# Optimization experiments

Hardware: AMD Instinct MI355X
Metric: run time of the kernel (lower is better)

The kernel has to match this reference:

```python
"""Hybrid streaming encoder trunk: one inference step for two request groups sharing the same weights.

Each of the DEPTH layers is
  h  = RMSNorm_pre(x)
  P  = h @ w_in   (single combined input projection; columns split among conv-mixer, RWKV-7 and the two branch gates)
  A  = short gated conv branch : B * conv3_causal(C * xin) -> w_conv_out (D_MODEL wide)
  Bb = RWKV-7 time mixing branch (token shift, data-dependent decay, generalized delta rule state) -> w_rwkv_out
  m  = sigmoid(gate_A) * A + sigmoid(gate_B) * Bb ;  x += RMSNorm_post(m @ w_o)
  x += RMSNorm_post(SwiGLU(RMSNorm_pre(x)))

Inputs:
  x_prompt    (BATCH, SEQ, D_MODEL)             first chunks of new streams (positions 0..SEQ-1, no history)
  x_sample    (DEC_BATCH, DEC_SEQ, D_MODEL)     next frames of running streams (positions PAST_LEN..)
  state_conv  (DEPTH, DEC_BATCH, CONV_W-1, D_CONV)      last two conv inputs (C * xin) per layer
  state_shift (DEPTH, DEC_BATCH, RWKV_COLS)             last projected RWKV row (token-shift buffer)
  state_wkv   (DEPTH, DEC_BATCH, N_HEADS, HEAD_SIZE, HEAD_SIZE)  RWKV-7 matrix state S[value, key]
  followed by the per-layer weights (leading DEPTH axis).
Returns the tuple
  (y_prompt     (BATCH, SEQ, D_MODEL),
   y_sample     (DEC_BATCH, DEC_SEQ, D_MODEL),
   conv_prompt  (DEPTH, BATCH, CONV_W-1, D_CONV),
   shift_prompt (DEPTH, BATCH, RWKV_COLS),
   wkv_prompt   (DEPTH, BATCH, N_HEADS, HEAD_SIZE, HEAD_SIZE),
   conv_sample  (DEPTH, DEC_BATCH, CONV_W-1, D_CONV),
   shift_sample (DEPTH, DEC_BATCH, RWKV_COLS),
   wkv_sample   (DEPTH, DEC_BATCH, N_HEADS, HEAD_SIZE, HEAD_SIZE))
"""
import jax, jax.numpy as jnp
from jax import lax

D_MODEL = 1024
BATCH = 1
SEQ = 16384
DEPTH = 2
DEC_BATCH = 32
DEC_SEQ = 64

D_CONV = D_MODEL // 2
CONV_W = 3
D_RWKV = D_MODEL // 2
HEAD_SIZE = 64
N_HEADS = D_RWKV // HEAD_SIZE
D_DECAY_LORA = 64
D_AAA_LORA = 64
D_GATE_LORA = 128
LN_X_EPS = 64e-5
D_FF = ((8 * D_MODEL // 3 + 255) // 256) * 256
RMS_EPS = 1e-6

OFF_CONV_X = 0
OFF_CONV_B = D_CONV
OFF_CONV_C = 2 * D_CONV
OFF_RWKV = 3 * D_CONV
RWKV_COLS = 3 * D_RWKV + D_DECAY_LORA + D_AAA_LORA + D_GATE_LORA
OFF_GATE = OFF_RWKV + RWKV_COLS
IN_COLS = OFF_GATE + 2 * D_MODEL
R_R = 0
R_K = D_RWKV
R_V = 2 * D_RWKV
R_W = 3 * D_RWKV
R_A = R_W + D_DECAY_LORA
R_G = R_A + D_AAA_LORA


def _rms_norm(x, g):
    xf = x.astype(jnp.float32)
    y = xf * lax.rsqrt(jnp.mean(xf * xf, axis=-1, keepdims=True) + RMS_EPS)
    return (y * g.astype(jnp.float32)).astype(x.dtype)


def _wkv_scan(s0, r, w, k, v, a, b):
    """Per-token RWKV-7 recurrence. r,w,k,v,a,b: (B,T,H,N) f32; s0: (B,H,N,N) with S[b,h,value,key].
    S_t = S_{t-1} diag(w_t) + (S_{t-1} a_t) b_t^T + v_t k_t^T ;  y_t = S_t r_t"""
    def step(s, inp):
        r_t, w_t, k_t, v_t, a_t, b_t = inp
        sa = jnp.einsum('bhij,bhj->bhi', s, a_t)
        s = s * w_t[:, :, None, :] + sa[..., None] * b_t[:, :, None, :] + v_t[..., None] * k_t[:, :, None, :]
        y = jnp.einsum('bhij,bhj->bhi', s, r_t)
        return s, y
    xs = tuple(jnp.moveaxis(t, 1, 0) for t in (r, w, k, v, a, b))
    s_fin, ys = lax.scan(step, s0, xs)
    return jnp.moveaxis(ys, 0, 1), s_fin


def _mixer(h, conv_state, shift_state, wkv_state, p):
    bsz, t_len, _ = h.shape
    proj = jnp.einsum('btd,dc->btc', h, p["w_in"])

    xin = proj[..., OFF_CONV_X:OFF_CONV_X + D_CONV]
    bg = proj[..., OFF_CONV_B:OFF_CONV_B + D_CONV]
    cg = proj[..., OFF_CONV_C:OFF_CONV_C + D_CONV]
    u = cg * xin
    u_pad = jnp.concatenate([conv_state.astype(u.dtype), u], axis=1)
    cw = p["conv_w"]
    y_conv = cw[0] * u_pad[:, 0:t_len] + cw[1] * u_pad[:, 1:t_len + 1] + cw[2] * u_pad[:, 2:t_len + 2]
    new_conv = u_pad[:, -(CONV_W - 1):]
    branch_a = jnp.einsum('btc,cd->btd', bg * y_conv, p["w_conv_out"])

    pr = proj[..., OFF_RWKV:OFF_RWKV + RWKV_COLS]
    prev = jnp.concatenate([shift_state.astype(pr.dtype)[:, None], pr[:, :-1]], axis=1)
    ps = pr + (prev - pr) * p["mu_shift"]
    new_shift = pr[:, -1]
    r = ps[..., R_R:R_R + D_RWKV]
    k = ps[..., R_K:R_K + D_RWKV]
    v = ps[..., R_V:R_V + D_RWKV]
    wl = ps[..., R_W:R_W + D_DECAY_LORA]
    al = ps[..., R_A:R_A + D_AAA_LORA]
    gl = ps[..., R_G:R_G + D_GATE_LORA]

    w_raw = (p["w_decay0"] + jnp.tanh(wl) @ p["w_decay2"]).astype(jnp.float32)
    w_raw = -jax.nn.softplus(-w_raw) - 0.5
    decay = jnp.exp(-jnp.exp(w_raw))
    a = jax.nn.sigmoid((p["a0"] + al @ p["a2"]).astype(jnp.float32))
    g = jax.nn.sigmoid(gl) @ p["g2"]

    hs = (bsz, t_len, N_HEADS, HEAD_SIZE)
    rf = r.astype(jnp.float32).reshape(hs)
    vf = v.astype(jnp.float32).reshape(hs)
    kf = k.astype(jnp.float32)
    kk = (kf * p["k_k"].astype(jnp.float32)).reshape(hs)
    kk = kk / jnp.maximum(jnp.sqrt(jnp.sum(kk * kk, axis=-1, keepdims=True)), 1e-12)
    kf = (kf * (1.0 + (a - 1.0) * p["k_a"].astype(jnp.float32))).reshape(hs)
    a_h = a.reshape(hs)
    y, s_fin = _wkv_scan(wkv_state.astype(jnp.float32), rf, decay.reshape(hs), kf, vf, -kk, kk * a_h)

    mu = jnp.mean(y, axis=-1, keepdims=True)
    var = jnp.mean(jnp.square(y - mu), axis=-1, keepdims=True)
    yn = ((y - mu) * lax.rsqrt(var + LN_X_EPS)).reshape(bsz, t_len, D_RWKV)
    yn = yn * p["ln_x_w"].astype(jnp.float32) + p["ln_x_b"].astype(jnp.float32)
    bonus = jnp.sum(rf * kf * p["r_k"].astype(jnp.float32), axis=-1, keepdims=True) * vf
    y_r = (yn + bonus.reshape(bsz, t_len, D_RWKV)).astype(h.dtype)
    branch_b = jnp.einsum('btc,cd->btd', y_r * g, p["w_rwkv_out"])

    gates = jax.nn.sigmoid(proj[..., OFF_GATE:OFF_GATE + 2 * D_MODEL])
    merged = gates[..., :D_MODEL] * branch_a + gates[..., D_MODEL:] * branch_b
    out = jnp.einsum('btd,de->bte', merged, p["w_o"])
    return out, new_conv, new_shift, s_fin


def _layer(x, conv_state, shift_state, wkv_state, p):
    m, new_conv, new_shift, new_wkv = _mixer(_rms_norm(x, p["norm_mix_pre"]), conv_state, shift_state, wkv_state, p)
    x = x + _rms_norm(m, p["norm_mix_post"])
    h = _rms_norm(x, p["norm_ffn_pre"])
    up = jnp.einsum('btd,df->btf', h, p["w_ffn_up"])
    f = jnp.einsum('btf,fd->btd', jax.nn.silu(up[..., :D_FF]) * up[..., D_FF:], p["w_ffn_down"])
    x = x + _rms_norm(f, p["norm_ffn_post"])
    return x, new_conv.astype(x.dtype), new_shift.astype(x.dtype), new_wkv.astype(x.dtype)


def setup_inputs(seed: int = 0) -> dict:
    key = jax.random.key(seed)
    ks = jax.random.split(key, 32)
    nrm = lambda i, shape, s: jax.random.normal(ks[i], shape, jnp.float32) * s
    L = DEPTH
    return {
        "x_prompt": nrm(0, (BATCH, SEQ, D_MODEL), 1.0),
        "x_sample": nrm(1, (DEC_BATCH, DEC_SEQ, D_MODEL), 1.0),
        "state_conv": nrm(2, (L, DEC_BATCH, CONV_W - 1, D_CONV), 1.0),
        "state_shift": nrm(3, (L, DEC_BATCH, RWKV_COLS), 1.0),
        "state_wkv": nrm(4, (L, DEC_BATCH, N_HEADS, HEAD_SIZE, HEAD_SIZE), 0.3),
        "norm_mix_pre": 1.0 + nrm(5, (L, D_MODEL), 0.05),
        "norm_mix_post": 1.0 + nrm(6, (L, D_MODEL), 0.05),
        "w_in": nrm(7, (L, D_MODEL, IN_COLS), D_MODEL ** -0.5),
        "mu_shift": jax.random.uniform(ks[8], (L, RWKV_COLS), jnp.float32, 0.1, 0.9),
        "conv_w": nrm(9, (L, CONV_W, D_CONV), CONV_W ** -0.5),
        "w_decay0": nrm(10, (L, D_RWKV), 0.5) - 0.5,
        "w_decay2": nrm(11, (L, D_DECAY_LORA, D_RWKV), 0.1),
        "a0": nrm(12, (L, D_RWKV), 0.1),
        "a2": nrm(13, (L, D_AAA_LORA, D_RWKV), 0.5 * D_AAA_LORA ** -0.5),
        "g2": nrm(14, (L, D_GATE_LORA, D_RWKV), D_GATE_LORA ** -0.5),
        "k_k": 0.85 + nrm(15, (L, D_RWKV), 0.05),
        "k_a": 1.0 + nrm(16, (L, D_RWKV), 0.05),
        "r_k": nrm(17, (L, N_HEADS, HEAD_SIZE), 0.1),
        "ln_x_w": 1.0 + nrm(18, (L, D_RWKV), 0.05),
        "ln_x_b": nrm(19, (L, D_RWKV), 0.01),
        "w_conv_out": nrm(20, (L, D_CONV, D_MODEL), D_CONV ** -0.5),
        "w_rwkv_out": nrm(21, (L, D_RWKV, D_MODEL), D_RWKV ** -0.5),
        "w_o": nrm(22, (L, D_MODEL, D_MODEL), D_MODEL ** -0.5),
        "norm_ffn_pre": 1.0 + nrm(23, (L, D_MODEL), 0.05),
        "norm_ffn_post": 1.0 + nrm(24, (L, D_MODEL), 0.05),
        "w_ffn_up": nrm(25, (L, D_MODEL, 2 * D_FF), D_MODEL ** -0.5),
        "w_ffn_down": nrm(26, (L, D_FF, D_MODEL), D_FF ** -0.5),
    }


def reference(x_prompt, x_sample, state_conv, state_shift, state_wkv,
              norm_mix_pre, norm_mix_post, w_in, mu_shift, conv_w,
              w_decay0, w_decay2, a0, a2, g2, k_k, k_a, r_k, ln_x_w, ln_x_b,
              w_conv_out, w_rwkv_out, w_o, norm_ffn_pre, norm_ffn_post,
              w_ffn_up, w_ffn_down):
    dt = x_prompt.dtype
    xp, xs = x_prompt, x_sample
    conv_p, shift_p, wkv_p, conv_s, shift_s, wkv_s = [], [], [], [], [], []
    for l in range(DEPTH):
        p = dict(norm_mix_pre=norm_mix_pre[l], norm_mix_post=norm_mix_post[l], w_in=w_in[l],
                 mu_shift=mu_shift[l], conv_w=conv_w[l], w_decay0=w_decay0[l], w_decay2=w_decay2[l],
                 a0=a0[l], a2=a2[l], g2=g2[l], k_k=k_k[l], k_a=k_a[l], r_k=r_k[l],
                 ln_x_w=ln_x_w[l], ln_x_b=ln_x_b[l], w_conv_out=w_conv_out[l],
                 w_rwkv_out=w_rwkv_out[l], w_o=w_o[l], norm_ffn_pre=norm_ffn_pre[l],
                 norm_ffn_post=norm_ffn_post[l], w_ffn_up=w_ffn_up[l], w_ffn_down=w_ffn_down[l])
        xp, c1, s1, k1 = _layer(xp,
                                jnp.zeros((BATCH, CONV_W - 1, D_CONV), dt),
                                jnp.zeros((BATCH, RWKV_COLS), dt),
                                jnp.zeros((BATCH, N_HEADS, HEAD_SIZE, HEAD_SIZE), dt), p)
        xs, c2, s2, k2 = _layer(xs, state_conv[l], state_shift[l], state_wkv[l], p)
        conv_p.append(c1); shift_p.append(s1); wkv_p.append(k1)
        conv_s.append(c2); shift_s.append(s2); wkv_s.append(k2)
    return (xp, xs,
            jnp.stack(conv_p, 0), jnp.stack(shift_p, 0), jnp.stack(wkv_p, 0),
            jnp.stack(conv_s, 0), jnp.stack(shift_s, 0), jnp.stack(wkv_s, 0))
```

## Files before the change

### kernel.hip

```cpp
#include <hip/hip_runtime.h>
#include <cstdio>
#include <cstdint>

#ifndef REP_MASK
#define REP_MASK 0
#endif
#ifndef MK_PER_PHASE
#define MK_PER_PHASE 0
#endif

namespace pg8 {
#define PG8_LAS __attribute__((address_space(3)))
typedef unsigned short bf16_t;
typedef short bf16x8 __attribute__((ext_vector_type(8)));
typedef float f32x4 __attribute__((ext_vector_type(4)));
typedef float f32x2 __attribute__((ext_vector_type(2)));
typedef unsigned u32x4 __attribute__((ext_vector_type(4)));
constexpr int BM = 256, BK = 64, HALF = 128, HTB = HALF * BK * 2, STAGE_BYTES = 8 * HTB, NXCD = 8, WGM = 8;

__host__ __device__ __forceinline__ int lds_byte(int r, int c) { const int st = (r >> 4) * 2 + (c >> 5), rr = r & 15, cc = c & 31, ob = rr * 64 + cc * 2; return st * 1024 + (ob ^ (((ob >> 9) & 1) << 5)); }
__host__ __device__ __forceinline__ void stage_rc(int b, int& R, int& C) { const int st = b / 1024, sb = b % 1024, swz = sb ^ (((sb >> 9) & 1) << 5); R = (st >> 1) * 16 + swz / 64; C = (st & 1) * 32 + (swz % 64) / 2; }
__host__ __device__ __forceinline__ int perm32(int rho) { const int n = rho >> 4, i = rho & 15; return 8 * (i >> 2) + 4 * n + (i & 3); }

struct Unit { int pm, pn; };
// ... 21 lines not shown
    __device__ __forceinline__ void operator()(const f32x4 (&acc)[2][2][4][2], const Unit& u, int wr, int wc, int fr, int fq) const {
        const int row0 = u.pm * BM + wr * 64 + fr, col0 = u.pn * BM + wc * 32 + 4 * fq;
#pragma unroll
        for (int ai = 0; ai < 2; ++ai)
#pragma unroll
            for (int m = 0; m < 4; ++m) { float* rowp = C + (size_t)(row0 + ai * HALF + m * 16) * ldc + col0;
#pragma unroll
                for (int bj = 0; bj < 2; ++bj)
#pragma unroll
                    for (int n = 0; n < 2; ++n) *(f32x4*)(rowp + bj * HALF + n * 16) = acc[ai][bj][m][n]; }
    }
};
template <int MODE> struct EpiBf {
    static constexpr bool PERM = true;
    bf16_t* O0; int ld0; bf16_t* O1; int ld1; int split;
    __device__ __forceinline__ void operator()(const f32x4 (&acc)[2][2][4][2], const Unit& u, int wr, int wc, int fr, int fq) const {
        const int row0 = u.pm * BM + wr * 64 + fr; int colt = u.pn * BM; bf16_t* base = O0; int ldc = ld0;
        if (MODE == 0 && colt >= split) { base = O1; ldc = ld1; colt -= split; }
        const int col0 = colt + wc * 32 + 8 * fq;
#pragma unroll
        for (int ai = 0; ai < 2; ++ai)
#pragma unroll
            for (int m = 0; m < 4; ++m) { bf16_t* rowp = base + (size_t)(row0 + ai * HALF + m * 16) * ldc + col0;
#pragma unroll
                for (int bj = 0; bj < 2; ++bj) { f32x4 v0 = acc[ai][bj][m][0], v1 = acc[ai][bj][m][1];
                    if (MODE == 1) {
#pragma unroll
                        for (int e = 0; e < 4; ++e) { v0[e] = sigmoidf_(v0[e]); v1[e] = sigmoidf_(v1[e]); } }
                    if (MODE == 2) { const u32x4 gw = *(const u32x4*)(rowp + bj * HALF);
                        v0[0] *= bf_lo(gw.x); v0[1] *= bf_hi(gw.x); v0[2] *= bf_lo(gw.y); v0[3] *= bf_hi(gw.y);
                        v1[0] *= bf_lo(gw.z); v1[1] *= bf_hi(gw.z); v1[2] *= bf_lo(gw.w); v1[3] *= bf_hi(gw.w); }
                    u32x4 w; w.x = cvt_pk_bf16(v0[0], v0[1]); w.y = cvt_pk_bf16(v0[2], v0[3]); w.z = cvt_pk_bf16(v1[0], v1[1]); w.w = cvt_pk_bf16(v1[2], v1[3]);
                    *(u32x4*)(rowp + bj * HALF) = w; } }
    }
};
struct EpiSwiglu {
    static constexpr bool PERM = true;
    bf16_t* H; int ldc;
    __device__ __forceinline__ void operator()(const f32x4 (&acc)[2][2][4][2], const Unit& u, int wr, int wc, int fr, int fq) const {
        const int row0 = u.pm * BM + wr * 64 + fr, col0 = u.pn * HALF + wc * 32 + 8 * fq;
#pragma unroll
        for (int ai = 0; ai < 2; ++ai)
#pragma unroll
            for (int m = 0; m < 4; ++m) { bf16_t* rowp = H + (size_t)(row0 + ai * HALF + m * 16) * ldc + col0;
                f32x4 v0 = acc[ai][0][m][0], v1 = acc[ai][0][m][1]; const f32x4 g0 = acc[ai][1][m][0], g1 = acc[ai][1][m][1];
#pragma unroll
                for (int e = 0; e < 4; ++e) { v0[e] = v0[e] * sigmoidf_(v0[e]) * g0[e]; v1[e] = v1[e] * sigmoidf_(v1[e]) * g1[e]; }
                u32x4 w; w.x = cvt_pk_bf16(v0[0], v0[1]); w.y = cvt_pk_bf16(v0[2], v0[3]); w.z = cvt_pk_bf16(v1[0], v1[1]); w.w = cvt_pk_bf16(v1[2], v1[3]);
                *(u32x4*)rowp = w; }
    }
};

typedef _Float16 half8 __attribute__((ext_vector_type(8)));
struct EpiLora {
    static constexpr bool PERM = true;
    unsigned char* ws; size_t owd, oal, ogo; const float* wd0; const float* a0;
    __device__ __forceinline__ void operator()(const f32x4 (&acc)[2][2][4][2], const Unit& u, int wr, int wc, int fr, int fq) const {
        const int row0 = u.pm * BM + wr * 64 + fr, colt = u.pn * BM, seg = colt >> 9, cb = (colt & 511) + wc * 32 + 8 * fq;
        float* WD = (float*)(ws + owd); _Float16* AL = (_Float16*)(ws + oal); _Float16* GO = (_Float16*)(ws + ogo);
#pragma unroll
        for (int bj = 0; bj < 2; ++bj) {
            f32x4 c00 = (f32x4){0.f, 0.f, 0.f, 0.f}, c01 = c00;
            if (seg == 0) { c00 = *(const f32x4*)(wd0 + cb + bj * HALF); c01 = *(const f32x4*)(wd0 + cb + bj * HALF + 4); }
            else if (seg == 1) { c00 = *(const f32x4*)(a0 + cb + bj * HALF); c01 = *(const f32x4*)(a0 + cb + bj * HALF + 4); }
#pragma unroll
            for (int ai = 0; ai < 2; ++ai)
// ... 106 lines not shown
#undef PG8_LDB
#undef PG8_MMA
#undef PG8_WAIT_V
#undef PG8_WAIT_L
#undef PG8_BAR
#undef PG8_SCHED
#undef PG8_APTR
#undef PG8_BPTR
}
}

constexpr int DM = 1024, TP = 16384, NSB = 32, TS = 64, MT = TP + NSB * TS;
constexpr int DEPTH = 2, DC = 512, DR = 512, NH = 8, HS = 64;
constexpr int RWC = 1792, NCR = 3328, NGATE = 2048, INC = 5376, DFF = 2816;
constexpr int CH = 128, NCH = TP / CH;
constexpr float RMS_EPS = 1e-6f, LNX_EPS = 64e-5f;

constexpr size_t MiB = 1u << 20;
constexpr size_t WS_CTL = 0, CTL_ZERO_BYTES = 64 * 1024;
constexpr size_t WS_W = 1 * MiB;
constexpr size_t W_INA = WS_W, W_ING = W_INA + (size_t)NCR * DM * 2, W_CR = W_ING + (size_t)NGATE * DM * 2, W_O2 = W_CR + (size_t)2048 * 512 * 2;
constexpr size_t W_UP = WS_W, W_DN = W_UP + (size_t)2 * DFF * DM * 2;
constexpr size_t WS_SS = 18 * MiB;
constexpr size_t WS_XB = 34 * MiB;
constexpr size_t WS_PC = 70 * MiB;
constexpr size_t WS_WD = 70 * MiB, WS_AL = 106 * MiB;
constexpr size_t WS_PR = 124 * MiB;
constexpr size_t WS_CA = 187 * MiB;
constexpr size_t WS_GO = 205 * MiB;
constexpr size_t WS_PQ = 223 * MiB;
constexpr size_t WS_YB = 223 * MiB;
constexpr size_t WS_XL = 223 * MiB, WS_WL = 233 * MiB;
constexpr size_t WS_GATES = 70 * MiB;
constexpr size_t WS_MOUT = 142 * MiB;
constexpr size_t WS_H = 70 * MiB;
constexpr size_t WS_FOUT = 169 * MiB;
constexpr size_t WS_END = 256 * MiB;
static_assert(W_O2 + (size_t)1024 * 2048 * 2 <= WS_SS && W_DN + (size_t)DM * DFF * 2 <= WS_SS, "weights");
static_assert(WS_SS + (size_t)NCH * NH * 16384 <= WS_XB && WS_XB + (size_t)MT * DM * 2 <= WS_PC && WS_PC + (size_t)MT * 1536 * 2 <= WS_PR && WS_PR + (size_t)MT * RWC * 2 <= WS_CA, "map1");
static_assert(WS_CA + (size_t)MT * 512 * 2 <= WS_GO && WS_GO + (size_t)MT * 512 * 2 <= WS_PQ && WS_PQ + (size_t)NCH * NH * 32768 <= WS_END, "map2");
static_assert(WS_WD + (size_t)MT * 512 * 4 <= WS_AL && WS_AL + (size_t)MT * 512 * 2 <= WS_PR, "map3");
static_assert(WS_GATES + (size_t)MT * 2048 * 2 <= WS_MOUT && WS_MOUT + (size_t)MT * DM * 4 <= WS_PQ && WS_H + (size_t)MT * DFF * 2 <= WS_FOUT && WS_FOUT + (size_t)MT * DM * 4 <= WS_END, "map4");
constexpr int CW_BAR = 4096;

constexpr size_t O_Y = 0, O_CONVP = (size_t)MT * DM, O_SHIFTP = O_CONVP + 2 * 2 * 512, O_WKVP = O_SHIFTP + 2 * RWC, O_CONVS = O_WKVP + 2 * 8 * 4096,
                 O_SHIFTS = O_CONVS + (size_t)2 * 32 * 2 * 512, O_WKVS = O_SHIFTS + (size_t)2 * 32 * RWC, O_END = O_WKVS + (size_t)2 * 32 * 8 * 4096;

constexpr int RING_BYTES = 131072, MISC_OFF = RING_BYTES + 320, LDS_BYTES = 147456;

#define GAS __attribute__((address_space(1)))
#define LAS __attribute__((address_space(3)))
typedef unsigned short bf16;
typedef unsigned v4u __attribute__((ext_vector_type(4)));
typedef unsigned v2u __attribute__((ext_vector_type(2)));
typedef float f32x4 __attribute__((ext_vector_type(4)));
typedef float f32x16 __attribute__((ext_vector_type(16)));
typedef short bf16x8 __attribute__((ext_vector_type(8)));
typedef GAS unsigned gu32;
#define LDS_WAIT() asm volatile("s_waitcnt lgkmcnt(0)" ::: "memory")
#define VM_WAIT() asm volatile("s_waitcnt vmcnt(0)" ::: "memory")
__device__ __forceinline__ unsigned f2bf(float f) { unsigned u = __builtin_bit_cast(unsigned, f); return (u + 0x7fffu + ((u >> 16) & 1u)) >> 16; }
__device__ __forceinline__ unsigned pk2(float lo, float hi) { return f2bf(lo) | (f2bf(hi) << 16); }
__device__ __forceinline__ float bf2f(unsigned short b) { return __uint_as_float((unsigned)b << 16); }
__device__ __forceinline__ float sigm(float x) { return 1.0f / (1.0f + __expf(-x)); }

#define XB_TMO      128
#define XB_XCNT(j)  (256  + 64 * (j))
#define XB_XSUB(j)  (1280 + 64 * (j))
#define XB_XGEN(j)  (2304 + 64 * (j))
#define XB_TOP      3328
#define XB_TOPGEN   3392
#define XCD_BAR_WORDS 3456
#define XB_SPIN_CAP (1u << 18)
__device__ __forceinline__ unsigned xb_ld(unsigned* p)              { return __hip_atomic_load(p, __ATOMIC_RELAXED, __HIP_MEMORY_SCOPE_AGENT); }
__device__ __forceinline__ unsigned xb_add(unsigned* p, unsigned v) { return __hip_atomic_fetch_add(p, v, __ATOMIC_RELAXED, __HIP_MEMORY_SCOPE_AGENT); }
// ... 296 lines not shown
#define PHASE_BEGIN(N) if (PH_ACTIVE(N)) { for (int rep_ = 0; rep_ < ((((REP_MASK) >> (N)) & 1) ? 2 : 1); ++rep_) { const int k = (N); (void)k; \
        unsigned ones_ = ~0u; asm volatile("" : "+s"(ones_)); \
        int lane_id = (int)__builtin_amdgcn_mbcnt_hi(ones_, __builtin_amdgcn_mbcnt_lo(ones_, 0u)); asm volatile("" : "+v"(lane_id)); \
        int bx = bx0, G = G0, wave = wave0, l = l0; asm volatile("" : "+s"(bx), "+s"(G), "+s"(wave), "+s"(l)); \
        const int lane = lane_id, tid = wave * 64 + lane_id, gw = bx * 8 + wave, NGW = G * 8; (void)tid; (void)gw; (void)lane; (void)NGW; \
        size_t zoff = 0; asm volatile("" : "+s"(zoff)); \
        unsigned char* ws = args.ws + zoff; float* out = args.out + zoff; (void)out; (void)ws;
#define PHASE_END(N) } PH_BAR(N) }
__global__ void __launch_bounds__(512, 2) mega(Args args) {
    extern __shared__ __attribute__((aligned(16))) unsigned char lds_raw[];
    LAS unsigned char* lds = (LAS unsigned char*)lds_raw;
    volatile LAS unsigned* MISC = (volatile LAS unsigned*)(lds + MISC_OFF);
    const int G0 = gridDim.x, bx0 = blockIdx.x, wave0 = __builtin_amdgcn_readfirstlane((int)threadIdx.x >> 6);
    for (int u = threadIdx.x; u < (LDS_BYTES - RING_BYTES) / 4; u += 512) ((LAS unsigned*)(lds + RING_BYTES))[u] = 0u;
    __syncthreads();
    XcdBarrier bar; bar.bar = (unsigned*)(args.ws + WS_CTL) + CW_BAR; bar.x = 0; bar.st = nullptr;
    if (!MK_PER_PHASE) bar = xcd_barrier_post((unsigned*)(args.ws + WS_CTL) + CW_BAR, MISC + 8);

#define INP(i) (args.in[opq(i)])
#define WSP(T, off) ((T*)(ws + (off)))
    for (int l0 = 0; l0 < DEPTH; ++l0) {
        PHASE_BEGIN(0)
            const float* w_in = INP(7) + (size_t)l * DM * INC; bf16* WinA = WSP(bf16, W_INA); bf16* WinG = WSP(bf16, W_ING); bf16* Wcr = WSP(bf16, W_CR); bf16* Wo2 = WSP(bf16, W_O2); bf16* XB = WSP(bf16, WS_XB);
            LAS float* scr = (LAS float*)(lds + wave * 16384);
            constexpr int I_IN = 16 * (INC / 32), I_C = 8 * 32, I_O = 16 * 32, NIT = I_IN + 2 * I_C + I_O;
            for (int it = gw; it < NIT; it += NGW) {
                int r = it;
                if (r < I_IN) { const int nb = r % (INC / 32), kb = r / (INC / 32); const int n0 = nb * 32;
                    if (n0 < NCR) transpose_item(w_in, INC, kb * 64, n0, WinA, DM, 0, 0, scr, lane); else transpose_item(w_in + NCR, INC, kb * 64, n0 - NCR, WinG, DM, 0, 0, scr, lane);
                    continue; }
                r -= I_IN;
                if (r < I_C) { transpose_item(INP(20) + (size_t)l * DC * DM, DM, (r / 32) * 64, (r % 32) * 32, Wcr, 512, 0, 0, scr, lane); continue; } r -= I_C;
                if (r < I_C) { transpose_item(INP(21) + (size_t)l * DR * DM, DM, (r / 32) * 64, (r % 32) * 32, Wcr, 512, 1024, 0, scr, lane); continue; } r -= I_C;
                { const float* wo = INP(22) + (size_t)l * DM * DM; transpose_item(wo, DM, (r / 32) * 64, (r % 32) * 32, Wo2, 2048, 0, 0, scr, lane); transpose_item(wo, DM, (r / 32) * 64, (r % 32) * 32, Wo2, 2048, 0, 1024, scr, lane); }
            }
            {
                bf16* WL = WSP(bf16, WS_WL); const float* wd2 = INP(11) + (size_t)l * 64 * 512; const float* a2 = INP(13) + (size_t)l * 64 * 512; const float* g2 = INP(14) + (size_t)l * 128 * 512;
                for (int idx = gw * 64 + lane; idx < 1536 * 32; idx += NGW * 64) {
                    const int n = idx % 1536, o8 = idx / 1536, seg = n >> 9, nn = n & 511, k0 = 8 * o8; float v[8];
#pragma unroll
                    for (int e = 0; e < 8; ++e) { const int kk = k0 + e; v[e] = (seg == 0) ? (kk < 64 ? wd2[(size_t)kk * 512 + nn] : 0.f) : (seg == 1) ? ((kk >= 64 && kk < 128) ? a2[(size_t)(kk - 64) * 512 + nn] : 0.f) : (kk >= 128 ? g2[(size_t)(kk - 128) * 512 + nn] : 0.f); }
                    v4u o; o.x = pk2(v[0], v[1]); o.y = pk2(v[2], v[3]); o.z = pk2(v[4], v[5]); o.w = pk2(v[6], v[7]);
                    *(GAS v4u*)(WL + (size_t)n * 256 + k0) = o;
                }
            }
            if (l == 0) { const float* g = INP(5);
                const float* x_prompt = INP(0); const float* x_sample = INP(1);
                for (int m = gw; m < MT; m += NGW) { const float* xr = (m < TP) ? x_prompt + (size_t)m * DM : x_sample + (size_t)(m - TP) * DM; rms_row_to_bf16(xr, g, XB + (size_t)m * DM, lane); } }
        PHASE_END(0)
        PHASE_BEGIN(1)
            bf16* XB = WSP(bf16, WS_XB); bf16* WinA = WSP(bf16, W_INA); bf16* PC = WSP(bf16, WS_PC); bf16* PR = WSP(bf16, WS_PR);
            pg8::Gemm g{XB, XB, 1 << 30, WinA, DM, DM, DM}; pg8::StaticOrder S; S.init(MT, NCR, G, bx);
            pg8::EpiBf<0> E{PC, 1536, PR, RWC, 1536};
            pg8::gemm_phase<pg8::EpiBf<0>, pg8::StaticOrder, true>(lds, g, S, E, tid);
        PHASE_END(1)
        PHASE_BEGIN(2)
            const bf16* PC = WSP(bf16, WS_PC); const bf16* PR = WSP(bf16, WS_PR); bf16* CA = WSP(bf16, WS_CA);
            const float* cw = INP(9) + (size_t)l * 3 * DC; const float* stc = INP(2) + (size_t)l * NSB * 2 * DC;
            const int c0 = lane * 8;
            float w0[8], w1[8], w2[8];
#pragma unroll
            for (int e = 0; e < 8; ++e) { w0[e] = cw[c0 + e]; w1[e] = cw[512 + c0 + e]; w2[e] = cw[1024 + c0 + e]; }
            bf16* XL = WSP(bf16, WS_XL); const float* mu = INP(8) + (size_t)l * RWC; const float* sts = INP(3) + (size_t)l * NSB * RWC;
            const f32x4 mu4 = *(const GAS f32x4*)(mu + 1536 + 4 * lane);
            for (int m = gw; m < MT; m += NGW) {
                int pos, len, sb; row_info(m, pos, len, sb);
                {
// ... 22 lines not shown
                else {
#pragma unroll
                  for (int e = 0; e < 8; ++e) u0[e] = (sb >= 0) ? stc[(size_t)sb * 1024 + (size_t)(pos == 1 ? 512 : 0) + c0 + e] : 0.f; }
                v4u o;
                { float y[8];
#pragma unroll
                  for (int e = 0; e < 8; ++e) y[e] = bg[e] * (w0[e] * u0[e] + w1[e] * u1[e] + w2[e] * u2[e]);
                  o.x = pk2(y[0], y[1]); o.y = pk2(y[2], y[3]); o.z = pk2(y[4], y[5]); o.w = pk2(y[6], y[7]); }
                *(GAS v4u*)(CA + (size_t)m * 512 + c0) = o;
                if (pos >= len - 2) {
                    const int j = pos - (len - 2);
                    float* dst = (sb < 0) ? out + O_CONVP + (size_t)l * 1024 + j * 512 + c0 : out + O_CONVS + ((size_t)(l * NSB + sb) * 2 + j) * 512 + c0;
                    *(GAS f32x4*)dst = (f32x4){u2[0], u2[1], u2[2], u2[3]}; *(GAS f32x4*)(dst + 4) = (f32x4){u2[4], u2[5], u2[6], u2[7]};
                    if (pos == len - 1) {
                        float* sd = (sb < 0) ? out + O_SHIFTP + (size_t)l * RWC : out + O_SHIFTS + (size_t)(l * NSB + sb) * RWC; const bf16* rp = PR + (size_t)m * RWC;
                        for (int c = lane; c < RWC; c += 64) sd[c] = bf2f(rp[c]);
                    }
                }
            }
        PHASE_END(2)
        PHASE_BEGIN(3)
            bf16* XL = WSP(bf16, WS_XL); bf16* WL = WSP(bf16, WS_WL);
            int k256 = 256; asm volatile("" : "+s"(k256));
            pg8::Gemm g{XL, XL, 1 << 30, WL, k256, k256, k256}; pg8::StaticOrder S; S.init(MT, 1536, G, bx);
            pg8::EpiLora E{ws, WS_WD, WS_AL, WS_GO, INP(10) + (size_t)l * 512, INP(12) + (size_t)l * 512};
            pg8::gemm_phase<pg8::EpiLora, pg8::StaticOrder, true>(lds, g, S, E, tid);
        PHASE_END(3)
        PHASE_BEGIN(4)
            float* PQ = WSP(float, WS_PQ); float* SS = WSP(float, WS_SS);
            ScanCtx C; C.PR = WSP(bf16, WS_PR); C.WD = WSP(float, WS_WD); C.AL = WSP(_Float16, WS_AL); C.GO = WSP(_Float16, WS_GO); C.YB = WSP(bf16, WS_YB); C.mu = INP(8) + (size_t)l * RWC; C.k_k = INP(15) + (size_t)l * 512; C.k_a = INP(16) + (size_t)l * 512;
            C.r_k = INP(17) + (size_t)l * 512; C.lnw = INP(18) + (size_t)l * 512; C.lnb = INP(19) + (size_t)l * 512;
            LAS float* st = (LAS float*)(lds + wave * 16384);
            if (k == 4) {
                for (int it = gw; it < (NCH - 1) * NH * 2; it += NGW) {
                    const int kind = it & 1, h = (it >> 1) & 7, c = it >> 4;
                    float* o = PQ + ((size_t)(c * NH + h) * 2 + kind) * 4096;
                    if (kind == 0) scan_task<0>(C, st, lane, h, c * CH, CH, nullptr, c > 0, nullptr, nullptr, o);
                    else scan_task<1>(C, st, lane, h, c * CH, CH, nullptr, c > 0, nullptr, nullptr, o);
                }
            } else {
                const float* sts = INP(3) + (size_t)l * NSB * RWC; const float* stw = INP(4) + (size_t)l * NSB * NH * 4096;
                for (int it = gw; it < NCH * NH + NSB * NH; it += NGW) {
                    if (it < NCH * NH) { const int h = it & 7, c = it >> 3;
                        scan_task<2>(C, st, lane, h, c * CH, CH, nullptr, c > 0, nullptr, c > 0 ? SS + (size_t)(c * NH + h) * 4096 : nullptr,
                                     c == NCH - 1 ? out + O_WKVP + (size_t)(l * NH + h) * 4096 : nullptr);
                    } else { const int j = it - NCH * NH, h = j & 7, b = j >> 3;
                        scan_task<2>(C, st, lane, h, TP + 64 * b, TS, sts + (size_t)b * RWC, false, stw + (size_t)(b * NH + h) * 4096, nullptr, out + O_WKVS + (size_t)((l * NSB + b) * NH + h) * 4096);
                    }
                }
            }
        PHASE_END(4)
        PHASE_BEGIN(5)
            if (bx < NH) {
                const int h = bx;
                const unsigned char* PQb = (const unsigned char*)WSP(float, WS_PQ); float* SS = WSP(float, WS_SS);
                LAS unsigned char* RING = lds; LAS unsigned char* BF = lds + 98304;
                const int hh = lane >> 5, mm = lane & 31;
#define S2_UNIT(c) (PQb + (size_t)((c) * NH + h) * 32768)
                if (wave >= 4) {
                    const unsigned wo = (unsigned)(wave - 4) * 4096u;
#define S2_FILL(c) do { const unsigned char* src_ = S2_UNIT(c) + wo + lane * 16; LAS unsigned char* dst_ = RING + ((c) % 3) * 32768 + wo; \
                        _Pragma("unroll") for (int i_ = 0; i_ < 4; ++i_) { \
                            __builtin_amdgcn_global_load_lds((const unsigned*)(src_ + i_ * 1024), (LAS unsigned*)(dst_ + i_ * 1024), 16, 0, 0); \
                            __builtin_amdgcn_global_load_lds((const unsigned*)(src_ + 16384 + i_ * 1024), (LAS unsigned*)(dst_ + 16384 + i_ * 1024), 16, 0, 0); } } while (0)
                    S2_FILL(0); S2_FILL(1);
                    asm volatile("s_waitcnt vmcnt(8)" ::: "memory"); __builtin_amdgcn_s_barrier();
                    for (int c = 0; c < NCH - 1; ++c) {
                        if (c + 2 < NCH - 1) { S2_FILL(c + 2); asm volatile("s_waitcnt vmcnt(8)" ::: "memory"); }
                        else asm volatile("s_waitcnt vmcnt(0)" ::: "memory");
                        __builtin_amdgcn_s_barrier();
                    }
                } else {
                    const int mt = wave >> 1, nt = wave & 1;
                    __builtin_amdgcn_s_barrier();
                    for (int c = 0; c < NCH - 1; ++c) {
// ... 10 lines not shown
                                    const LAS unsigned char* ap = slot + (((kt * 2 + s) * 2 + mt) * 2048) + lane * 16;
                                    const LAS unsigned char* bp = BF + (c & 1) * 16384 + (((kt * 2 + nt) * 2 + s) * 2048) + lane * 16;
                                    const bf16x8 ah = *(const LAS bf16x8*)ap, al = *(const LAS bf16x8*)(ap + 1024), bh = *(const LAS bf16x8*)bp, bl = *(const LAS bf16x8*)(bp + 1024);
                                    d = __builtin_amdgcn_mfma_f32_32x32x16_bf16(ah, bh, d, 0, 0, 0);
                                    d = __builtin_amdgcn_mfma_f32_32x32x16_bf16(al, bh, d, 0, 0, 0);
                                    d = __builtin_amdgcn_mfma_f32_32x32x16_bf16(ah, bl, d, 0, 0, 0);
                                }
                        }
                        float* So = SS + (size_t)((c + 1) * NH + h) * 4096;
#pragma unroll
                        for (int r = 0; r < 16; ++r) So[(32 * mt + (r & 3) + 8 * (r >> 2) + 4 * hh) * 64 + 32 * nt + mm] = d[r];
#pragma unroll
                        for (int s = 0; s < 2; ++s) { unsigned hb[8]; float v[8];
#pragma unroll
                            for (int j = 0; j < 8; ++j) { v[j] = d[8 * s + j]; hb[j] = f2bf(v[j]); v[j] -= __uint_as_float(hb[j] << 16); }
                            v4u hi, lo;
                            hi.x = hb[0] | (hb[1] << 16); hi.y = hb[2] | (hb[3] << 16); hi.z = hb[4] | (hb[5] << 16); hi.w = hb[6] | (hb[7] << 16);
                            lo.x = pk2(v[0], v[1]); lo.y = pk2(v[2], v[3]); lo.z = pk2(v[4], v[5]); lo.w = pk2(v[6], v[7]);
                            LAS unsigned char* dst = BF + ((c + 1) & 1) * 16384 + (((mt * 2 + nt) * 2 + s) * 2048) + lane * 16;
                            *(LAS v4u*)dst = hi; *(LAS v4u*)(dst + 1024) = lo; }
                        LDS_WAIT(); __builtin_amdgcn_s_barrier();
                    }
                }
#undef S2_FILL
#undef S2_UNIT
            }
        PHASE_END(5)
        PHASE_BEGIN(6)
            float* PQ = WSP(float, WS_PQ); float* SS = WSP(float, WS_SS);
            ScanCtx C; C.PR = WSP(bf16, WS_PR); C.WD = WSP(float, WS_WD); C.AL = WSP(_Float16, WS_AL); C.GO = WSP(_Float16, WS_GO); C.YB = WSP(bf16, WS_YB); C.mu = INP(8) + (size_t)l * RWC; C.k_k = INP(15) + (size_t)l * 512; C.k_a = INP(16) + (size_t)l * 512;
            C.r_k = INP(17) + (size_t)l * 512; C.lnw = INP(18) + (size_t)l * 512; C.lnb = INP(19) + (size_t)l * 512;
            LAS float* st = (LAS float*)(lds + wave * 16384);
            if (k == 4) {
                for (int it = gw; it < (NCH - 1) * NH * 2; it += NGW) {
                    const int kind = it & 1, h = (it >> 1) & 7, c = it >> 4;
                    float* o = PQ + ((size_t)(c * NH + h) * 2 + kind) * 4096;
                    if (kind == 0) scan_task<0>(C, st, lane, h, c * CH, CH, nullptr, c > 0, nullptr, nullptr, o);
                    else scan_task<1>(C, st, lane, h, c * CH, CH, nullptr, c > 0, nullptr, nullptr, o);
                }
            } else {
                const float* sts = INP(3) + (size_t)l * NSB * RWC; const float* stw = INP(4) + (size_t)l * NSB * NH * 4096;
                for (int it = gw; it < NCH * NH + NSB * NH; it += NGW) {
                    if (it < NCH * NH) { const int h = it & 7, c = it >> 3;
                        scan_task<2>(C, st, lane, h, c * CH, CH, nullptr, c > 0, nullptr, c > 0 ? SS + (size_t)(c * NH + h) * 4096 : nullptr,
                                     c == NCH - 1 ? out + O_WKVP + (size_t)(l * NH + h) * 4096 : nullptr);
                    } else { const int j = it - NCH * NH, h = j & 7, b = j >> 3;
                        scan_task<2>(C, st, lane, h, TP + 64 * b, TS, sts + (size_t)b * RWC, false, stw + (size_t)(b * NH + h) * 4096, nullptr, out + O_WKVS + (size_t)((l * NSB + b) * NH + h) * 4096);
                    }
                }
            }
        PHASE_END(6)
        PHASE_BEGIN(7)
            bf16* XB = WSP(bf16, WS_XB); bf16* WinG = WSP(bf16, W_ING); bf16* GATES = WSP(bf16, WS_GATES);
            pg8::Gemm g{XB, XB, 1 << 30, WinG, DM, DM, DM}; pg8::StaticOrder S; S.init(MT, NGATE, G, bx);
            pg8::EpiBf<1> E{GATES, 2048, nullptr, 0, 0};
            pg8::gemm_phase<pg8::EpiBf<1>, pg8::StaticOrder, true>(lds, g, S, E, tid);
        PHASE_END(7)
        PHASE_BEGIN(8)
            bf16* CA = WSP(bf16, WS_CA); bf16* YB = WSP(bf16, WS_YB); bf16* Wcr = WSP(bf16, W_CR); bf16* GATES = WSP(bf16, WS_GATES);
            pg8::Gemm g{CA, YB, 4, Wcr, 512, 512, 512}; pg8::StaticOrder S; S.init(MT, 2048, G, bx);
            pg8::EpiBf<2> E{GATES, 2048, nullptr, 0, 0};
            pg8::gemm_phase<pg8::EpiBf<2>, pg8::StaticOrder, true>(lds, g, S, E, tid);
        PHASE_END(8)
        PHASE_BEGIN(9)
            bf16* GATES = WSP(bf16, WS_GATES); bf16* Wo2 = WSP(bf16, W_O2); float* MOUT = WSP(float, WS_MOUT);
            pg8::Gemm g{GATES, GATES, 1 << 30, Wo2, 2048, 2048, 2048}; pg8::StaticOrder S; S.init(MT, DM, G, bx);
            pg8::EpiF32 E{MOUT, DM};
            pg8::gemm_phase<pg8::EpiF32, pg8::StaticOrder, true>(lds, g, S, E, tid);
        PHASE_END(9)
        PHASE_BEGIN(10)
            const float* MOUT = WSP(float, WS_MOUT); bf16* XB = WSP(bf16, WS_XB); bf16* Wup = WSP(bf16, W_UP); bf16* Wdn = WSP(bf16, W_DN); const float* x_prompt = INP(0); const float* x_sample = INP(1);
            const float* g1 = INP(6) + (size_t)l * DM; const float* g2 = INP(23) + (size_t)l * DM;
            for (int m = gw; m < MT; m += NGW) {
                const float* xin = (l == 0) ? ((m < TP) ? x_prompt + (size_t)m * DM : x_sample + (size_t)(m - TP) * DM) : out + (size_t)m * DM;
                resid_norm_row(MOUT + (size_t)m * DM, xin, g1, out + (size_t)m * DM, g2, XB + (size_t)m * DM, lane);
            }
            LAS float* scr = (LAS float*)(lds + wave * 16384);
            const float* wup = INP(25) + (size_t)l * DM * 2 * DFF; const float* wdn = INP(26) + (size_t)l * DFF * DM;
            constexpr int I_UP = 16 * (2 * DFF / 32), I_DN = (DFF / 64) * 32;
            for (int it = gw; it < I_UP + I_DN; it += NGW) {
                if (it < I_UP) { const int nb = it % (2 * DFF / 32), kb = it / (2 * DFF / 32), n0 = nb * 32;
                    const int f = (n0 < DFF) ? n0 : n0 - DFF; const int drow = 256 * (f / 128) + (n0 < DFF ? 0 : 128) + (f % 128);
                    transpose_item(wup + n0, 2 * DFF, kb * 64, 0, Wup, DM, drow, 0, scr, lane);
                } else { const int r = it - I_UP; transpose_item(wdn, DM, (r / 32) * 64, (r % 32) * 32, Wdn, DFF, 0, 0, scr, lane); }
            }
        PHASE_END(10)
        PHASE_BEGIN(11)
            bf16* XB = WSP(bf16, WS_XB); bf16* Wup = WSP(bf16, W_UP); bf16* HB = WSP(bf16, WS_H);
            pg8::Gemm g{XB, XB, 1 << 30, Wup, DM, DM, DM}; pg8::StaticOrder S; S.init(MT, 2 * DFF, G, bx);
            pg8::EpiSwiglu E{HB, DFF};
            pg8::gemm_phase<pg8::EpiSwiglu, pg8::StaticOrder, true>(lds, g, S, E, tid);
        PHASE_END(11)
        PHASE_BEGIN(12)
            bf16* HB = WSP(bf16, WS_H); bf16* Wdn = WSP(bf16, W_DN); float* FOUT = WSP(float, WS_FOUT);
            pg8::Gemm g{HB, HB, 1 << 30, Wdn, DFF, DFF, DFF}; pg8::StaticOrder S; S.init(MT, DM, G, bx);
            pg8::EpiF32 E{FOUT, DM};
            pg8::gemm_phase<pg8::EpiF32, pg8::StaticOrder, true>(lds, g, S, E, tid);
        PHASE_END(12)
        PHASE_BEGIN(13)
// ... 30 lines not shown
```

Baseline: 2.672 ms.

## Merge gated branch outputs before w_o GEMM and rebalance scan work across waves

Phase 8's epilogue now multiplies each branch output by its sigmoid gate and sums the two branches into a single D_MODEL-wide bf16 buffer. A paired tile ordering makes the same workgroup compute the first-branch tile and then the second-branch tile, so the read-modify-write is ordered. That halves the K dimension of the w_o GEMM (2048 to 1024) and the duplicated transposed w_o weight. The RWKV scan loops are also re-partitioned so specific waves take specific task kinds and the decode-stream tasks go to one dedicated wave. The risks are extra bf16 rounding from summing in bf16, a dependence on tile-ordering correctness, and possible scan load imbalance.

Result: faster. 2.566 ms (-4.0%).

```diff
diff --git a/kernel.hip b/kernel.hip
--- a/kernel.hip
+++ b/kernel.hip
@@ -77,6 +77,36 @@
                         v1[0] *= bf_lo(gw.z); v1[1] *= bf_hi(gw.z); v1[2] *= bf_lo(gw.w); v1[3] *= bf_hi(gw.w); }
                     u32x4 w; w.x = cvt_pk_bf16(v0[0], v0[1]); w.y = cvt_pk_bf16(v0[2], v0[3]); w.z = cvt_pk_bf16(v1[0], v1[1]); w.w = cvt_pk_bf16(v1[2], v1[3]);
                     *(u32x4*)(rowp + bj * HALF) = w; } }
+    }
+};
+struct PairOrder {
+    int G, c;
+    __host__ __device__ bool next(int i, Unit& u) const {
+        const int pr = i >> 1, half = i & 1; const long L = (long)pr * G + c; constexpr int nwg = 288, nM = 72, nN = 4; if (L >= nwg) return false;
+        int wgid = (int)L; { const int q = nwg / NXCD, xcd = wgid % NXCD, off = wgid / NXCD; wgid = xcd * q + off; }
+        const int nig = WGM * nN, gid = wgid / nig, fm = gid * WGM, gsz = (nM - fm) < WGM ? (nM - fm) : WGM;
+        u.pm = fm + ((wgid % nig) % gsz); u.pn = (wgid % nig) / gsz + 4 * half; return true;
+    }
+};
+struct EpiMerge {
+    static constexpr bool PERM = true;
+    const bf16_t* GT; bf16_t* MG;
+    __device__ __forceinline__ void operator()(const f32x4 (&acc)[2][2][4][2], const Unit& u, int wr, int wc, int fr, int fq) const {
+        const int row0 = u.pm * BM + wr * 64 + fr, gcol0 = u.pn * BM + wc * 32 + 8 * fq, mcol0 = (u.pn & 3) * BM + wc * 32 + 8 * fq; const bool second = u.pn >= 4;
+#pragma unroll
+        for (int ai = 0; ai < 2; ++ai)
+#pragma unroll
+            for (int m = 0; m < 4; ++m) { const size_t row = (size_t)(row0 + ai * HALF + m * 16);
+#pragma unroll
+                for (int bj = 0; bj < 2; ++bj) { f32x4 v0 = acc[ai][bj][m][0], v1 = acc[ai][bj][m][1];
+                    const u32x4 gw = *(const u32x4*)(GT + row * 2048 + gcol0 + bj * HALF); bf16_t* mp = MG + row * 1024 + mcol0 + bj * HALF;
+                    v0[0] *= bf_lo(gw.x); v0[1] *= bf_hi(gw.x); v0[2] *= bf_lo(gw.y); v0[3] *= bf_hi(gw.y);
+                    v1[0] *= bf_lo(gw.z); v1[1] *= bf_hi(gw.z); v1[2] *= bf_lo(gw.w); v1[3] *= bf_hi(gw.w);
+                    if (second) { const u32x4 pw = *(const u32x4*)mp;
+                        v0[0] += bf_lo(pw.x); v0[1] += bf_hi(pw.x); v0[2] += bf_lo(pw.y); v0[3] += bf_hi(pw.y);
+                        v1[0] += bf_lo(pw.z); v1[1] += bf_hi(pw.z); v1[2] += bf_lo(pw.w); v1[3] += bf_hi(pw.w); }
+                    u32x4 w; w.x = cvt_pk_bf16(v0[0], v0[1]); w.y = cvt_pk_bf16(v0[2], v0[3]); w.z = cvt_pk_bf16(v1[0], v1[1]); w.w = cvt_pk_bf16(v1[2], v1[3]);
+                    *(u32x4*)mp = w; } }
     }
 };
 struct EpiSwiglu {
@@ -249,15 +279,16 @@
 constexpr size_t WS_YB = 223 * MiB;
 constexpr size_t WS_XL = 223 * MiB, WS_WL = 233 * MiB;
 constexpr size_t WS_GATES = 70 * MiB;
-constexpr size_t WS_MOUT = 142 * MiB;
+constexpr size_t WS_MERGED = 142 * MiB;
+constexpr size_t WS_MOUT = 178 * MiB;
 constexpr size_t WS_H = 70 * MiB;
 constexpr size_t WS_FOUT = 169 * MiB;
 constexpr size_t WS_END = 256 * MiB;
-static_assert(W_O2 + (size_t)1024 * 2048 * 2 <= WS_SS && W_DN + (size_t)DM * DFF * 2 <= WS_SS, "weights");
+static_assert(W_O2 + (size_t)1024 * 1024 * 2 <= WS_SS && W_DN + (size_t)DM * DFF * 2 <= WS_SS, "weights");
 static_assert(WS_SS + (size_t)NCH * NH * 16384 <= WS_XB && WS_XB + (size_t)MT * DM * 2 <= WS_PC && WS_PC + (size_t)MT * 1536 * 2 <= WS_PR && WS_PR + (size_t)MT * RWC * 2 <= WS_CA, "map1");
 static_assert(WS_CA + (size_t)MT * 512 * 2 <= WS_GO && WS_GO + (size_t)MT * 512 * 2 <= WS_PQ && WS_PQ + (size_t)NCH * NH * 32768 <= WS_END, "map2");
 static_assert(WS_WD + (size_t)MT * 512 * 4 <= WS_AL && WS_AL + (size_t)MT * 512 * 2 <= WS_PR, "map3");
-static_assert(WS_GATES + (size_t)MT * 2048 * 2 <= WS_MOUT && WS_MOUT + (size_t)MT * DM * 4 <= WS_PQ && WS_H + (size_t)MT * DFF * 2 <= WS_FOUT && WS_FOUT + (size_t)MT * DM * 4 <= WS_END, "map4");
+static_assert(WS_GATES + (size_t)MT * 2048 * 2 <= WS_MERGED && WS_MERGED + (size_t)MT * DM * 2 <= WS_MOUT && WS_MOUT + (size_t)MT * DM * 4 <= WS_END && WS_H + (size_t)MT * DFF * 2 <= WS_FOUT && WS_FOUT + (size_t)MT * DM * 4 <= WS_END, "map4");
 constexpr int CW_BAR = 4096;
 
 constexpr size_t O_Y = 0, O_CONVP = (size_t)MT * DM, O_SHIFTP = O_CONVP + 2 * 2 * 512, O_WKVP = O_SHIFTP + 2 * RWC, O_CONVS = O_WKVP + 2 * 8 * 4096,
@@ -620,7 +651,7 @@
                 r -= I_IN;
                 if (r < I_C) { transpose_item(INP(20) + (size_t)l * DC * DM, DM, (r / 32) * 64, (r % 32) * 32, Wcr, 512, 0, 0, scr, lane); continue; } r -= I_C;
                 if (r < I_C) { transpose_item(INP(21) + (size_t)l * DR * DM, DM, (r / 32) * 64, (r % 32) * 32, Wcr, 512, 1024, 0, scr, lane); continue; } r -= I_C;
-                { const float* wo = INP(22) + (size_t)l * DM * DM; transpose_item(wo, DM, (r / 32) * 64, (r % 32) * 32, Wo2, 2048, 0, 0, scr, lane); transpose_item(wo, DM, (r / 32) * 64, (r % 32) * 32, Wo2, 2048, 0, 1024, scr, lane); }
+                { const float* wo = INP(22) + (size_t)l * DM * DM; transpose_item(wo, DM, (r / 32) * 64, (r % 32) * 32, Wo2, DM, 0, 0, scr, lane); }
             }
             {
                 bf16* WL = WSP(bf16, WS_WL); const float* wd2 = INP(11) + (size_t)l * 64 * 512; const float* a2 = INP(13) + (size_t)l * 64 * 512; const float* g2 = INP(14) + (size_t)l * 128 * 512;
@@ -709,15 +740,16 @@
             C.r_k = INP(17) + (size_t)l * 512; C.lnw = INP(18) + (size_t)l * 512; C.lnb = INP(19) + (size_t)l * 512;
             LAS float* st = (LAS float*)(lds + wave * 16384);
             if (k == 4) {
-                for (int it = gw; it < (NCH - 1) * NH * 2; it += NGW) {
-                    const int kind = it & 1, h = (it >> 1) & 7, c = it >> 4;
+                for (int u2 = (wave & 3) * G + bx; u2 < (NCH - 1) * NH; u2 += 4 * G) {
+                    const int kind = wave >> 2, h = u2 & 7, c = u2 >> 3;
                     float* o = PQ + ((size_t)(c * NH + h) * 2 + kind) * 4096;
                     if (kind == 0) scan_task<0>(C, st, lane, h, c * CH, CH, nullptr, c > 0, nullptr, nullptr, o);
                     else scan_task<1>(C, st, lane, h, c * CH, CH, nullptr, c > 0, nullptr, nullptr, o);
                 }
             } else {
                 const float* sts = INP(3) + (size_t)l * NSB * RWC; const float* stw = INP(4) + (size_t)l * NSB * NH * 4096;
-                for (int it = gw; it < NCH * NH + NSB * NH; it += NGW) {
+                for (int it = (wave < 4 ? wave * G + bx : (wave == 4 ? NCH * NH + bx : (1 << 30))); it < NCH * NH + NSB * NH; it += (wave < 4 ? 4 * G : G)) {
+                    if (wave < 4 && it >= NCH * NH) break;
                     if (it < NCH * NH) { const int h = it & 7, c = it >> 3;
                         scan_task<2>(C, st, lane, h, c * CH, CH, nullptr, c > 0, nullptr, c > 0 ? SS + (size_t)(c * NH + h) * 4096 : nullptr,
                                      c == NCH - 1 ? out + O_WKVP + (size_t)(l * NH + h) * 4096 : nullptr);
@@ -794,15 +826,16 @@
             C.r_k = INP(17) + (size_t)l * 512; C.lnw = INP(18) + (size_t)l * 512; C.lnb = INP(19) + (size_t)l * 512;
             LAS float* st = (LAS float*)(lds + wave * 16384);
             if (k == 4) {
-                for (int it = gw; it < (NCH - 1) * NH * 2; it += NGW) {
-                    const int kind = it & 1, h = (it >> 1) & 7, c = it >> 4;
+                for (int u2 = (wave & 3) * G + bx; u2 < (NCH - 1) * NH; u2 += 4 * G) {
+                    const int kind = wave >> 2, h = u2 & 7, c = u2 >> 3;
                     float* o = PQ + ((size_t)(c * NH + h) * 2 + kind) * 4096;
                     if (kind == 0) scan_task<0>(C, st, lane, h, c * CH, CH, nullptr, c > 0, nullptr, nullptr, o);
                     else scan_task<1>(C, st, lane, h, c * CH, CH, nullptr, c > 0, nullptr, nullptr, o);
                 }
             } else {
                 const float* sts = INP(3) + (size_t)l * NSB * RWC; const float* stw = INP(4) + (size_t)l * NSB * NH * 4096;
-                for (int it = gw; it < NCH * NH + NSB * NH; it += NGW) {
+                for (int it = (wave < 4 ? wave * G + bx : (wave == 4 ? NCH * NH + bx : (1 << 30))); it < NCH * NH + NSB * NH; it += (wave < 4 ? 4 * G : G)) {
+                    if (wave < 4 && it >= NCH * NH) break;
                     if (it < NCH * NH) { const int h = it & 7, c = it >> 3;
                         scan_task<2>(C, st, lane, h, c * CH, CH, nullptr, c > 0, nullptr, c > 0 ? SS + (size_t)(c * NH + h) * 4096 : nullptr,
                                      c == NCH - 1 ? out + O_WKVP + (size_t)(l * NH + h) * 4096 : nullptr);
@@ -819,14 +852,14 @@
             pg8::gemm_phase<pg8::EpiBf<1>, pg8::StaticOrder, true>(lds, g, S, E, tid);
         PHASE_END(7)
         PHASE_BEGIN(8)
-            bf16* CA = WSP(bf16, WS_CA); bf16* YB = WSP(bf16, WS_YB); bf16* Wcr = WSP(bf16, W_CR); bf16* GATES = WSP(bf16, WS_GATES);
-            pg8::Gemm g{CA, YB, 4, Wcr, 512, 512, 512}; pg8::StaticOrder S; S.init(MT, 2048, G, bx);
-            pg8::EpiBf<2> E{GATES, 2048, nullptr, 0, 0};
-            pg8::gemm_phase<pg8::EpiBf<2>, pg8::StaticOrder, true>(lds, g, S, E, tid);
+            bf16* CA = WSP(bf16, WS_CA); bf16* YB = WSP(bf16, WS_YB); bf16* Wcr = WSP(bf16, W_CR);
+            pg8::Gemm g{CA, YB, 4, Wcr, 512, 512, 512}; pg8::PairOrder S{G, bx};
+            pg8::EpiMerge E{WSP(bf16, WS_GATES), WSP(bf16, WS_MERGED)};
+            pg8::gemm_phase<pg8::EpiMerge, pg8::PairOrder, true>(lds, g, S, E, tid);
         PHASE_END(8)
         PHASE_BEGIN(9)
-            bf16* GATES = WSP(bf16, WS_GATES); bf16* Wo2 = WSP(bf16, W_O2); float* MOUT = WSP(float, WS_MOUT);
-            pg8::Gemm g{GATES, GATES, 1 << 30, Wo2, 2048, 2048, 2048}; pg8::StaticOrder S; S.init(MT, DM, G, bx);
+            bf16* MERGED = WSP(bf16, WS_MERGED); bf16* Wo2 = WSP(bf16, W_O2); float* MOUT = WSP(float, WS_MOUT);
+            pg8::Gemm g{MERGED, MERGED, 1 << 30, Wo2, DM, DM, DM}; pg8::StaticOrder S; S.init(MT, DM, G, bx);
             pg8::EpiF32 E{MOUT, DM};
             pg8::gemm_phase<pg8::EpiF32, pg8::StaticOrder, true>(lds, g, S, E, tid);
         PHASE_END(9)
```
